# Performance work log

Measured on AMD Instinct MI355X. Metric: run time of the kernel, lower is better.

The kernel has to match this reference:

```python
import jax, jax.numpy as jnp
from jax import lax
import numpy as np

D_MODEL = 4096
BATCH = 32
SEQ = 256
DEPTH = 2
DEC_BATCH = 8
DEC_SEQ = 1024
PAST_LEN = 512

GRID_W = 64
HEAD_DIM = 128
A_Q_HEADS = D_MODEL // (2 * HEAD_DIM)
A_KV_HEADS = A_Q_HEADS // 4
A_GROUPS = A_Q_HEADS // A_KV_HEADS
A_HALF_WIN = 128
A_BLOCK = 128
B_HEADS = D_MODEL // (2 * HEAD_DIM)
B_WIN_ROWS = 8
B_WIN_COLS = 16
A_WIDTH = A_Q_HEADS * HEAD_DIM
A_KV_WIDTH = A_KV_HEADS * HEAD_DIM
B_WIDTH = B_HEADS * HEAD_DIM
MIX_WIDTH = A_WIDTH + B_WIDTH
ATTN_SPLITS = (A_WIDTH, A_KV_WIDTH, A_KV_WIDTH, B_WIDTH, B_WIDTH, B_WIDTH, MIX_WIDTH)
ATTN_IN_WIDTH = sum(ATTN_SPLITS)
POOL_WINDOWS = (2, 4, 8, 16)
N_POOL_GROUPS = 4
POOL_WIDTH = D_MODEL
POOL_GROUP = POOL_WIDTH // N_POOL_GROUPS
ROPE_BASE = 10000.0
NORM_EPS = 1e-6
NEG_INF = -1e30
N_ATTN_LAYERS = (DEPTH + 1) // 2
N_POOL_LAYERS = DEPTH // 2


F32 = jnp.float32


def rmsnorm(x, g):
    xf = x.astype(F32)
    y = xf * lax.rsqrt(jnp.mean(xf * xf, axis=-1, keepdims=True) + NORM_EPS) * g.astype(F32)
    return y.astype(x.dtype)


def split_cols(a, widths):
    idx = [int(i) for i in np.cumsum(widths)[:-1]]
    return jnp.split(a, idx, axis=-1)


def axial_rope(n):
    t = jnp.arange(n)
    quarter = HEAD_DIM // 4
    inv_freq = ROPE_BASE ** (-jnp.arange(quarter, dtype=F32) / quarter)
    ang_r = (t // GRID_W).astype(F32)[:, None] * inv_freq
    ang_c = (t % GRID_W).astype(F32)[:, None] * inv_freq
    ang = jnp.concatenate([ang_r, ang_r, ang_c, ang_c], axis=-1)
    return jnp.cos(ang), jnp.sin(ang)


def apply_rope(x, cos, sin):
    quarter = HEAD_DIM // 4
    xr = x.reshape(x.shape[:-1] + (2, 2, quarter))
    rot = jnp.stack([-xr[..., 1, :], xr[..., 0, :]], axis=-2).reshape(x.shape)
    out = x.astype(F32) * cos[None, :, None, :] + rot.astype(F32) * sin[None, :, None, :]
    return out.astype(x.dtype)


def dense_attention(q, k, v, sink):
    b, n, hq, _ = q.shape
    kv = k.shape[2]
    g = hq // kv
    qg = q.reshape(b, n, kv, g, HEAD_DIM)
    s = jnp.einsum('bqkgd,bjkd->bkgqj', qg, k).astype(F32) * (HEAD_DIM ** -0.5)
    if sink is not None:
        s_sink = jnp.broadcast_to(sink.astype(F32).reshape(kv, g, 1, 1), s.shape[:-1] + (1,))
        s = jnp.concatenate([s, s_sink], axis=-1)
    p = jax.nn.softmax(s, axis=-1)[..., :n].astype(v.dtype)
    o = jnp.einsum('bkgqj,bjkd->bqkgd', p, v)
    return o.reshape(b, n, hq * HEAD_DIM)


def window_attention(q, k, v, ck, cv, sink):
    b, n = q.shape[:2]
    nb = n // A_BLOCK
    ctx_len = ck.shape[1]
    span = 3 * A_BLOCK
    scale = HEAD_DIM ** -0.5

    def band(t):
        tp = jnp.pad(t, ((0, 0), (A_BLOCK, A_BLOCK), (0, 0), (0, 0)))
        tp = tp.reshape(b, nb + 2, A_BLOCK, A_KV_HEADS, HEAD_DIM)
        return jnp.concatenate([tp[:, :nb], tp[:, 1:nb + 1], tp[:, 2:]], axis=2)

    kb, vb = band(k), band(v)
    qb = q.reshape(b, nb, A_BLOCK, A_KV_HEADS, A_GROUPS, HEAD_DIM)
    s_win = jnp.einsum('bnqkgd,bnjkd->bkgnqj', qb, kb).astype(F32) * scale
    qpos = jnp.arange(n).reshape(nb, A_BLOCK)
    kpos = jnp.arange(nb)[:, None] * A_BLOCK - A_BLOCK + jnp.arange(span)[None, :]
    valid = ((jnp.abs(qpos[:, :, None] - kpos[:, None, :]) <= A_HALF_WIN)
             & (kpos[:, None, :] >= 0) & (kpos[:, None, :] < n))
    s_win = jnp.where(valid, s_win, NEG_INF)
    s_ctx = jnp.einsum('bnqkgd,bjkd->bkgnqj', qb, ck).astype(F32) * scale
    s_sink = jnp.broadcast_to(sink.astype(F32).reshape(A_KV_HEADS, A_GROUPS, 1, 1, 1),
                              s_win.shape[:-1] + (1,))
    p = jax.nn.softmax(jnp.concatenate([s_win, s_ctx, s_sink], axis=-1), axis=-1)
    p_win = p[..., :span].astype(v.dtype)
    p_ctx = p[..., span:span + ctx_len].astype(v.dtype)
    o = (jnp.einsum('bkgnqj,bnjkd->bnqkgd', p_win, vb)
         + jnp.einsum('bkgnqj,bjkd->bnqkgd', p_ctx, cv))
    return o.reshape(b, n, A_Q_HEADS * HEAD_DIM)


def neighbourhood_attention(q, k, v, ck, cv, rpb):
    b, n = q.shape[:2]
    rows = n // GRID_W
    wr = min(B_WIN_ROWS, rows)
    kw = wr * GRID_W
    scale = HEAD_DIM ** -0.5
    r = jnp.arange(rows)
    row_start = jnp.clip(r - wr // 2, 0, rows - wr)
    row_idx = row_start[:, None] + jnp.arange(wr)[None, :]

    def gather_rows(t):
        tg = t.reshape(b, rows, GRID_W, B_HEADS, HEAD_DIM)[:, row_idx]
        return tg.reshape(b, rows, kw, B_HEADS, HEAD_DIM)

    kg, vg = gather_rows(k), gather_rows(v)
    qg = q.reshape(b, rows, GRID_W, B_HEADS, HEAD_DIM)
    s_nb = jnp.einsum('brchd,brjhd->bhrcj', qg, kg).astype(F32) * scale
    col = jnp.arange(GRID_W)
    col_start = jnp.clip(col - B_WIN_COLS // 2, 0, GRID_W - B_WIN_COLS)
    key_col = jnp.broadcast_to(col, (wr, GRID_W)).reshape(kw)
    key_row = jnp.repeat(row_idx, GRID_W, axis=1)
    col_ok = ((key_col[None, :] >= col_start[:, None])
              & (key_col[None, :] < col_start[:, None] + B_WIN_COLS))
    dr = jnp.clip(key_row - r[:, None] + B_WIN_ROWS - 1, 0, 2 * B_WIN_ROWS - 2)
    dc = jnp.clip(key_col[None, :] - col[:, None] + B_WIN_COLS - 1, 0, 2 * B_WIN_COLS - 2)
    bias = rpb[:, dr[:, None, :], dc[None, :, :]].astype(F32)
    s_nb = jnp.where(col_ok[None, None, None], s_nb + bias[None], NEG_INF)
    s_ctx = jnp.einsum('brchd,bjhd->bhrcj', qg, ck).astype(F32) * scale
    p = jax.nn.softmax(jnp.concatenate([s_nb, s_ctx], axis=-1), axis=-1)
    p_nb = p[..., :kw].astype(v.dtype)
    p_ctx = p[..., kw:].astype(v.dtype)
    o = (jnp.einsum('bhrcj,brjhd->brchd', p_nb, vg)
         + jnp.einsum('bhrcj,bjhd->brchd', p_ctx, cv))
    return o.reshape(b, n, B_HEADS * HEAD_DIM)


def attn_project(h, w_in):
    b, n = h.shape[:2]
    qa, ka, va, qb, kb, vb, gate = split_cols(h @ w_in, ATTN_SPLITS)
    heads = lambda t, nh: t.reshape(b, n, nh, HEAD_DIM)
    return (heads(qa, A_Q_HEADS), heads(ka, A_KV_HEADS), heads(va, A_KV_HEADS),
            heads(qb, B_HEADS), heads(kb, B_HEADS), heads(vb, B_HEADS), gate)


def attn_layer_context(h, w_in, sink, w_out):
    qa, ka, va, qb, kb, vb, gate = attn_project(h, w_in)
    oa = dense_attention(qa, ka, va, sink)
    ob = dense_attention(qb, kb, vb, None)
    o = jnp.concatenate([oa, ob], axis=-1) * jax.nn.silu(gate)
    return o @ w_out, ka, va, kb, vb


def attn_layer_latent(h, w_in, sink, rpb, w_out, ck_a, cv_a, ck_b, cv_b):
    qa, ka, va, qb, kb, vb, gate = attn_project(h, w_in)
    cos, sin = axial_rope(h.shape[1])
    qa = apply_rope(qa, cos, sin)
    ka = apply_rope(ka, cos, sin)
    oa = window_attention(qa, ka, va, ck_a, cv_a, sink)
    ob = neighbourhood_attention(qb, kb, vb, ck_b, cv_b, rpb)
    o = jnp.concatenate([oa, ob], axis=-1) * jax.nn.silu(gate)
    return o @ w_out


def pool_mixer(h, w_in, w_grp, scale, w_out):
    b, n = h.shape[:2]
    u, gate = jnp.split(h @ w_in, 2, axis=-1)
    ug = u.reshape(b, n, N_POOL_GROUPS, POOL_GROUP)
    cs = jnp.concatenate([jnp.zeros((b, 1, N_POOL_GROUPS, POOL_GROUP), F32),
                          jnp.cumsum(ug.astype(F32), axis=1)], axis=1)
    half = jnp.array(POOL_WINDOWS, dtype=jnp.int32) // 2
    t = jnp.arange(n)[:, None]
    lo = jnp.clip(t - half[None, :], 0, n)
    hi = jnp.clip(t + half[None, :], 0, n)
    gi = jnp.arange(N_POOL_GROUPS)[None, :]
    mean = (cs[:, hi, gi] - cs[:, lo, gi]) / (hi - lo).astype(F32)[None, :, :, None]
    pooled = mean.astype(u.dtype) - ug
    y = jnp.einsum('bngc,gcd->bngd', pooled, w_grp).reshape(b, n, POOL_WIDTH) * scale
    return (y * jax.nn.silu(gate)) @ w_out


def setup_inputs(seed: int = 0) -> dict:
    key = jax.random.key(seed)
    ks = jax.random.split(key, 20)
    nrm = lambda k, shape, s: jax.random.normal(k, shape, F32) * s
    d = D_MODEL
    return {
        'x_prompt': nrm(ks[0], (BATCH, SEQ, d), 1.0),
        'x_sample': nrm(ks[1], (DEC_BATCH, DEC_SEQ, d), 1.0),
        'c': nrm(ks[2], (DEC_BATCH, d), 1.0),
        'cache_a_k': nrm(ks[3], (DEC_BATCH, N_ATTN_LAYERS, PAST_LEN, A_KV_HEADS, HEAD_DIM), 1.0),
        'cache_a_v': nrm(ks[4], (DEC_BATCH, N_ATTN_LAYERS, PAST_LEN, A_KV_HEADS, HEAD_DIM), 1.0),
        'cache_b_k': nrm(ks[5], (DEC_BATCH, N_ATTN_LAYERS, PAST_LEN, B_HEADS, HEAD_DIM), 1.0),
        'cache_b_v': nrm(ks[6], (DEC_BATCH, N_ATTN_LAYERS, PAST_LEN, B_HEADS, HEAD_DIM), 1.0),
        'c_ctx': nrm(ks[7], (d,), 1.0),
        'w_ada': nrm(ks[8], (DEPTH, d, 3 * d), 0.5 * d ** -0.5),
        'b_ada': nrm(ks[9], (DEPTH, 3 * d), 0.02),
        'norm_g': 1.0 + nrm(ks[10], (DEPTH, d), 0.02),
        'w_in_attn': nrm(ks[11], (N_ATTN_LAYERS, d, ATTN_IN_WIDTH), d ** -0.5),
        'a_sink': nrm(ks[12], (N_ATTN_LAYERS, A_Q_HEADS), 0.5),
        'b_rpb': nrm(ks[13], (N_ATTN_LAYERS, B_HEADS, 2 * B_WIN_ROWS - 1, 2 * B_WIN_COLS - 1), 0.1),
        'w_out_attn': nrm(ks[14], (N_ATTN_LAYERS, MIX_WIDTH, d), MIX_WIDTH ** -0.5),
        'w_in_pool': nrm(ks[15], (N_POOL_LAYERS, d, 2 * POOL_WIDTH), d ** -0.5),
        'w_grp_pool': nrm(ks[16], (N_POOL_LAYERS, N_POOL_GROUPS, POOL_GROUP, POOL_GROUP), POOL_GROUP ** -0.5),
        'pool_scale': 1.0 + nrm(ks[17], (N_POOL_LAYERS, POOL_WIDTH), 0.02),
        'w_out_pool': nrm(ks[18], (N_POOL_LAYERS, POOL_WIDTH, d), POOL_WIDTH ** -0.5),
        'final_g': 1.0 + nrm(ks[19], (d,), 0.02),
    }

# ... rest of the reference not shown
```

## Files before the change

kernel.hip:

```cpp
#include <hip/hip_runtime.h>
#include <cstdio>
#include <cstdint>

#ifndef MK_N_LAUNCHES
#define MK_N_LAUNCHES 1
#endif

namespace pg8 {
#define PG8_LAS __attribute__((address_space(3)))
typedef unsigned short bf16_t;
typedef short bf16x8 __attribute__((ext_vector_type(8)));
typedef float f32x4 __attribute__((ext_vector_type(4)));
typedef unsigned u32x4 __attribute__((ext_vector_type(4)));
typedef int i32x4 __attribute__((ext_vector_type(4)));
typedef int i32x8 __attribute__((ext_vector_type(8)));
constexpr int BM = 256, BK = 64, HALF = 128, HTB = HALF * BK * 2  , STAGE_BYTES = 8 * HTB, NXCD = 8, WGM = 4;

__host__ __device__ __forceinline__ int lds_byte(int r, int c) { const int st = (r >> 4) * 2 + (c >> 5), rr = r & 15, cc = c & 31, ob = rr * 64 + cc * 2; return st * 1024 + (ob ^ (((ob >> 9) & 1) << 5)); }
__host__ __device__ __forceinline__ void stage_rc(int b, int& R, int& C) { const int st = b / 1024, sb = b % 1024, swz = sb ^ (((sb >> 9) & 1) << 5); R = (st >> 1) * 16 + swz / 64; C = (st & 1) * 32 + (swz % 64) / 2; }
__host__ __device__ __forceinline__ int perm32(int rho) { const int n = rho >> 4, i = rho & 15; return 8 * (i >> 2) + 4 * n + (i & 3); }

struct Unit { int pm, pn; };
struct Gemm { const bf16_t* A; const bf16_t* Bt; int M, N, K, lda, ldb, agrp, bgrp; };

// ... 254 lines not shown
        PG8_WAIT_V(4); PG8_BAR;
        PG8_STAGE(PG8_SB(1, 0), cB + kstep, voffB); PG8_STAGE(PG8_SA(1, 0), cA + kstep, voffA); PG8_STAGE(PG8_SB(1, 1), cB + hstepB + kstep, voffB);
        PG8_WAIT_V(6); PG8_BAR;
    }
    for (;;) {
        const bool has_next = S.next(ui + 1, nxt);
        const char* nA = has_next ? (const char*)g.A + (size_t)nxt.pm * tstepA + (g.agrp ? (size_t)(nxt.pn / g.agrp) * K * ES : (size_t)0) : cA; const char* nB = has_next ? (const char*)g.Bt + (size_t)nxt.pn * tstepB + (g.bgrp ? (size_t)(nxt.pm / g.bgrp) * K * ES : (size_t)0) : cB;
        for (int t = 0; t < nt; t += 2) {
            const bool last = (t == nt - 2);
            const char* a1 = cA + (size_t)(t + 1) * kstep;
            const char* a2 = last ? nA : cA + (size_t)(t + 2) * kstep; const char* b2 = last ? nB : cB + (size_t)(t + 2) * kstep;
            const char* a3 = a2 + kstep; const char* b3 = b2 + kstep;
            if (last && has_next) S.a_ready(nxt);
            if constexpr (SP2) {
            PG8_LDB(B0, 0, 0); PG8_LDB(B1, 0, 1); PG8_SCHED; PG8_LDA(At, 0, 0); PG8_STAGE(PG8_SA(1, 1), a1 + hstepA, voffA);
            PG8_WAIT_V(8); PG8_WAIT_L(0); PG8_BAR; PG8_MMA(0, 0, At, B0); PG8_MMA(0, 1, At, B1); PG8_BAR; PG8_SCHED;
            PG8_LDA(At, 0, 1); PG8_STAGE(PG8_SB(0, 0), b2, voffB); PG8_STAGE(PG8_SB(0, 1), b2 + hstepB, voffB); PG8_STAGE(PG8_SA(0, 0), a2, voffA);
            PG8_WAIT_V(8); PG8_WAIT_L(0); PG8_BAR; PG8_MMA(1, 0, At, B0); PG8_MMA(1, 1, At, B1); PG8_BAR; PG8_SCHED;
            PG8_LDB(B0, 1, 0); PG8_LDB(B1, 1, 1); PG8_SCHED; PG8_LDA(At, 1, 0); PG8_STAGE(PG8_SA(0, 1), a2 + hstepA, voffA);
            PG8_WAIT_V(8); PG8_WAIT_L(0); PG8_BAR; PG8_MMA(0, 0, At, B0); PG8_MMA(0, 1, At, B1); PG8_BAR; PG8_SCHED;
            PG8_LDA(At, 1, 1); PG8_STAGE(PG8_SB(1, 0), b3, voffB); PG8_STAGE(PG8_SB(1, 1), b3 + hstepB, voffB); PG8_STAGE(PG8_SA(1, 0), a3, voffA);
            PG8_WAIT_V(8); PG8_WAIT_L(0); PG8_BAR; PG8_MMA(1, 0, At, B0); PG8_MMA(1, 1, At, B1); PG8_BAR; PG8_SCHED;
            } else {
            PG8_LDB(B0, 0, 0); PG8_SCHED; PG8_LDA(At, 0, 0); PG8_STAGE(PG8_SA(1, 1), a1 + hstepA, voffA);
            PG8_WAIT_L(8); PG8_BAR; PG8_WAIT_L(0); PG8_MMA(0, 0, At, B0); PG8_BAR; PG8_SCHED;
            PG8_LDB(B1, 0, 1); PG8_STAGE(PG8_SB(0, 0), b2, voffB);
            PG8_BAR; PG8_WAIT_L(0); PG8_MMA(0, 1, At, B1); PG8_BAR;
            PG8_LDA(At, 0, 1); PG8_STAGE(PG8_SA(0, 0), a2, voffA);
            PG8_BAR; PG8_WAIT_L(0); PG8_MMA(1, 0, At, B0); PG8_BAR; PG8_SCHED;
            PG8_STAGE(PG8_SB(0, 1), b2 + hstepB, voffB);
            PG8_WAIT_V(6); PG8_BAR; PG8_MMA(1, 1, At, B1); PG8_BAR;
            PG8_LDB(B0, 1, 0); PG8_SCHED; PG8_LDA(At, 1, 0); PG8_STAGE(PG8_SA(0, 1), a2 + hstepA, voffA);
            PG8_WAIT_L(8); PG8_BAR; PG8_WAIT_L(0); PG8_MMA(0, 0, At, B0); PG8_BAR; PG8_SCHED;
            PG8_LDB(B1, 1, 1); PG8_STAGE(PG8_SB(1, 0), b3, voffB);
            PG8_BAR; PG8_WAIT_L(0); PG8_MMA(0, 1, At, B1); PG8_BAR;
            PG8_LDA(At, 1, 1); PG8_STAGE(PG8_SA(1, 0), a3, voffA);
            PG8_BAR; PG8_WAIT_L(0); PG8_MMA(1, 0, At, B0); PG8_BAR; PG8_SCHED;
            PG8_STAGE(PG8_SB(1, 1), b3 + hstepB, voffB);
            PG8_WAIT_V(6); PG8_BAR; PG8_MMA(1, 1, At, B1); PG8_BAR;
            }
        }
        if constexpr (ALIGN_EPI) { if (wr == 0) PG8_BAR; }
        if constexpr (F8) asm volatile("s_nop 15\n\ts_nop 15" ::: "memory");
        if constexpr (!Epi::AFTER_DRAIN) { E(acc, cur, wr, wc, fr, fq); S.done(cur); }
        if (!has_next) break;
#pragma unroll
        for (int a = 0; a < 2; ++a)
#pragma unroll
            for (int b = 0; b < 2; ++b)
#pragma unroll
                for (int m = 0; m < 4; ++m)
#pragma unroll
                    for (int n = 0; n < 2; ++n) acc[a][b][m][n] = (f32x4){0.f, 0.f, 0.f, 0.f};
        cur = nxt; cA = nA; cB = nB; ++ui;
        if constexpr (ALIGN_EPI) { if (wr == 1) PG8_BAR; }
    }
    PG8_WAIT_V(0);
    if constexpr (!ALIGN_EPI) { if (wr == 0) PG8_BAR; }
    PG8_BAR;
    if constexpr (Epi::AFTER_DRAIN) { E.fused(acc, cur, wr, wc, fr, fq, lds, wid, lane); S.done(cur); }
#undef PG8_SA
#undef PG8_SB
#undef PG8_STAGE
#undef PG8_LDA
#undef PG8_LDB
#undef PG8_MMA
#undef PG8_CAT
#undef PG8_WAIT_V
#undef PG8_WAIT_L
#undef PG8_BAR
#undef PG8_SCHED
}
}

namespace att {
typedef unsigned short bf16;
using bf16x8 = __attribute__((ext_vector_type(8))) short;
using s16x4  = __attribute__((ext_vector_type(4))) short;
using f32x16 = __attribute__((ext_vector_type(16))) float;
using u32x4  = __attribute__((ext_vector_type(4))) unsigned;
constexpr int HD_ = 128, NW = 8, QBLK = 32, KVBLK = 64, LDQ = 128  , LDO = 4096 + 128;
constexpr float SCALE = 0.088388347648318440f, INV_SCALE = 11.313708498984761f, THR = 8.f, NEG = -1e30f;
constexpr size_t SHM_V = KVBLK * HD_ * 2, SHM_K = KVBLK * HD_ * 2, OFF_WS = 2 * SHM_V + 2 * SHM_K, OFF_RPB = OFF_WS + NW * 64 * 4, OFF_STG = OFF_RPB + 3072, OFF_SINK = OFF_STG + NW * 32 * 272, SHM_ATTN = OFF_SINK + 64;
constexpr int STG_ROW = 272, STG_WAVE = 32 * STG_ROW;
#define KSWZ(row, colB) ((row) * 256 + ((colB) ^ (((row) & 7) << 4)))
#define SBAR() __builtin_amdgcn_sched_barrier(0)
__device__ __forceinline__ int crow(int r, int hi) { return (r & 3) + 8 * (r >> 2) + 4 * hi; }
__device__ __forceinline__ unsigned cvtpk(float lo, float hi) { unsigned r; asm volatile("v_cvt_pk_bf16_f32 %0, %1, %2" : "=v"(r) : "v"(lo), "v"(hi)); return r; }

struct Unit {
    const bf16* q;
    const bf16* kc; const bf16* vc; int nctx;
    const bf16* kl; const bf16* vl;
    int nt;
    int mask;
    int qpos0, kpos0;
    int has_sink, sink_i;
    const float* rpb;
    const bf16* gate; unsigned char* out;
};

__device__ __forceinline__ void partialSM(f32x16& p0, f32x16& p1, float& m_reg, float& mn, float& alpha) {
    constexpr float C = SCALE * 1.4426950408889634f;
    float pmax = p0[0];
#pragma unroll
    for (int r = 1; r < 16; ++r) pmax = fmaxf(pmax, p0[r]);
#pragma unroll
    for (int r = 0; r < 16; ++r) pmax = fmaxf(pmax, p1[r]);
    { auto rr = __builtin_amdgcn_permlane32_swap(__float_as_uint(pmax), __float_as_uint(pmax), false, false);
      pmax = fmaxf(__uint_as_float(rr[0]), __uint_as_float(rr[1])); }
    if (__builtin_expect(__all(pmax - m_reg <= THR / SCALE), 1)) { mn = m_reg; alpha = 1.f; }
    else { mn = fmaxf(m_reg, pmax); alpha = __builtin_amdgcn_exp2f((m_reg - mn) * C); m_reg = mn; }
    const float mnC = -mn * C;
#pragma unroll
    for (int r = 0; r < 16; ++r) p0[r] = fmaf(p0[r], C, mnC);
#pragma unroll
    for (int r = 0; r < 16; ++r) p1[r] = fmaf(p1[r], C, mnC);
#pragma unroll
    for (int r = 0; r < 16; ++r) p0[r] = __builtin_amdgcn_exp2f(p0[r]);
}
__device__ __forceinline__ void finishSM(f32x16& p0, f32x16& p1, float alpha, float& l_reg, bf16x8& pa0, bf16x8& pa1, bf16x8& pa2, bf16x8& pa3) {
#pragma unroll
    for (int r = 0; r < 16; ++r) p1[r] = __builtin_amdgcn_exp2f(p1[r]);
    float ps = 0;
#pragma unroll
    for (int r = 0; r < 16; ++r) ps += p0[r];
#pragma unroll
    for (int r = 0; r < 16; ++r) ps += p1[r];
    { auto rr = __builtin_amdgcn_permlane32_swap(__float_as_uint(ps), __float_as_uint(ps), false, false);
      ps = __uint_as_float(rr[0]) + __uint_as_float(rr[1]); }
    l_reg = l_reg * alpha + ps;
#define ATT_PK4(P, BASE, OUT) do { unsigned a0 = cvtpk(P[BASE + 0], P[BASE + 1]), a1 = cvtpk(P[BASE + 2], P[BASE + 3]);   \
    unsigned b0 = cvtpk(P[BASE + 4], P[BASE + 5]), b1 = cvtpk(P[BASE + 6], P[BASE + 7]);                              \
    auto r0 = __builtin_amdgcn_permlane32_swap(a0, b0, false, false); auto r1 = __builtin_amdgcn_permlane32_swap(a1, b1, false, false); \
    u32x4 w = {r0[0], r1[0], r0[1], r1[1]}; OUT = *reinterpret_cast<bf16x8*>(&w); } while (0)
    ATT_PK4(p0, 0, pa0); ATT_PK4(p0, 8, pa1); ATT_PK4(p1, 0, pa2); ATT_PK4(p1, 8, pa3);
#undef ATT_PK4
}
__device__ __forceinline__ void qkt(f32x16& p0, f32x16& p1, const char* Ks, const bf16x8* qr, int r32, int hi) {
    p0 = f32x16{}; p1 = f32x16{};
#pragma unroll
    for (int d0 = 0; d0 < 8; ++d0) { const int cb = (d0 * 16 + hi * 8) * 2;
        const bf16x8 b0 = *reinterpret_cast<const bf16x8*>(Ks + KSWZ(r32, cb));
        const bf16x8 b1 = *reinterpret_cast<const bf16x8*>(Ks + KSWZ(32 + r32, cb));
        p0 = __builtin_amdgcn_mfma_f32_32x32x16_bf16(b0, qr[d0], p0, 0, 0, 0);
        p1 = __builtin_amdgcn_mfma_f32_32x32x16_bf16(b1, qr[d0], p1, 0, 0, 0); }
}
__device__ __forceinline__ int v_st(int k, int c) { const int kk = (k & ~0xC) | ((k & 4) << 1) | ((k & 8) >> 1); return ((kk >> 3) * 4 + (c >> 5)) * 512 + ((kk & 7) * 32 + (c & 31)) * 2; }
__device__ __forceinline__ int v_rd_base(int lane) { return ((lane & 3) << 3) | (((lane >> 2) & 3) << 6) | (((lane >> 4) & 1) << 5) | (((lane >> 5) & 1) << 8); }
constexpr int v_rd_off(int d0, int ks, int half) { return d0 * 512 + ks * 4096 + half * 2048; }
template <int OFF> __device__ __forceinline__ s16x4 tr_read(int vb) {
    s16x4 r; asm volatile("ds_read_b64_tr_b16 %0, %1 offset:%2" : "=&v"(r) : "v"(vb), "i"(OFF) : "memory"); return r;
}
template <int D0> __device__ __forceinline__ void pv_one(f32x16& od, int vb, bf16x8 pa0, bf16x8 pa1, bf16x8 pa2, bf16x8 pa3) {
    const s16x4 l0 = tr_read<v_rd_off(D0, 0, 0)>(vb), h0 = tr_read<v_rd_off(D0, 0, 1)>(vb), l1 = tr_read<v_rd_off(D0, 1, 0)>(vb), h1 = tr_read<v_rd_off(D0, 1, 1)>(vb);
    const s16x4 l2 = tr_read<v_rd_off(D0, 2, 0)>(vb), h2 = tr_read<v_rd_off(D0, 2, 1)>(vb), l3 = tr_read<v_rd_off(D0, 3, 0)>(vb), h3 = tr_read<v_rd_off(D0, 3, 1)>(vb);
    asm volatile("s_waitcnt lgkmcnt(0)" ::: "memory"); SBAR();
#define ATT_PK(L, H) (bf16x8){L[0], L[1], L[2], L[3], H[0], H[1], H[2], H[3]}
    od = __builtin_amdgcn_mfma_f32_32x32x16_bf16(pa0, ATT_PK(l0, h0), od, 0, 0, 0);
    od = __builtin_amdgcn_mfma_f32_32x32x16_bf16(pa1, ATT_PK(l1, h1), od, 0, 0, 0);
    od = __builtin_amdgcn_mfma_f32_32x32x16_bf16(pa2, ATT_PK(l2, h2), od, 0, 0, 0);
    od = __builtin_amdgcn_mfma_f32_32x32x16_bf16(pa3, ATT_PK(l3, h3), od, 0, 0, 0);
#undef ATT_PK
}
__device__ __forceinline__ void pv_d0(f32x16* o, int vb, bf16x8 pa0, bf16x8 pa1, bf16x8 pa2, bf16x8 pa3) {
    pv_one<0>(o[0], vb, pa0, pa1, pa2, pa3); pv_one<1>(o[1], vb, pa0, pa1, pa2, pa3); pv_one<2>(o[2], vb, pa0, pa1, pa2, pa3); pv_one<3>(o[3], vb, pa0, pa1, pa2, pa3);
}
__device__ __forceinline__ void apply_mask(f32x16& p0, f32x16& p1, const Unit& u, int j, int wid, int r32, int hi, const float* rpb_l) {
    if (u.mask == 0 || j < u.nctx) return;
    const int jl = j - u.nctx;
    asm volatile("" : "+v"(r32), "+v"(hi));
    if (u.mask == 1) {
        const int qw0 = u.qpos0 + wid * QBLK, k0 = u.kpos0 + jl * KVBLK;
        if (qw0 + 31 - k0 <= 128 && k0 + 63 - qw0 <= 128) return;
        if (qw0 - (k0 + 63) > 128 || k0 - (qw0 + 31) > 128) {
#pragma unroll
            for (int r = 0; r < 16; ++r) { p0[r] = NEG; p1[r] = NEG; }
            return; }
        const int dl = qw0 + r32 - k0 - 4 * hi + 128;
#pragma unroll
        for (int r = 0; r < 16; ++r) { const int kc0 = (r & 3) + 8 * (r >> 2);
            p0[r] = (unsigned)(dl - kc0) > 256u ? NEG : p0[r]; p1[r] = (unsigned)(dl - kc0 - 32) > 256u ? NEG : p1[r]; }
    } else {
        const int rq = u.qpos0 + (wid >> 1), kr = u.kpos0 + jl;
        const int rs = rq - 4 < 0 ? 0 : (rq - 4 > 8 ? 8 : rq - 4);
        if (kr < rs || kr >= rs + 8) {
#pragma unroll
            for (int r = 0; r < 16; ++r) { p0[r] = NEG; p1[r] = NEG; }
            return; }
        const int c = (wid & 1) * 32 + r32, cs = c - 8 < 0 ? 0 : (c - 8 > 48 ? 48 : c - 8);
        const int lv = 4 * hi - cs;
        const float* tb = rpb_l + (kr - rq + 7) * 31 + (4 * hi - c + 15);
#pragma unroll
        for (int rg = 0; rg < 16; rg += 4) {
            float b0[4], b1[4];
#pragma unroll
            for (int e = 0; e < 4; ++e) { const int kc0 = ((rg + e) & 3) + 8 * ((rg + e) >> 2); b0[e] = tb[kc0]; b1[e] = tb[kc0 + 32]; }
#pragma unroll
            for (int e = 0; e < 4; ++e) { const int r = rg + e, kc0 = (r & 3) + 8 * (r >> 2);
                p0[r] = (unsigned)(kc0 + lv) < 16u ? p0[r] + b0[e] : NEG; p1[r] = (unsigned)(kc0 + 32 + lv) < 16u ? p1[r] + b1[e] : NEG; }
        }
    }
}

struct Regs { bf16x8 qr[8]; bf16x8 vs0[2], vs1[2], ks0[2], ks1[2]; float rpbv; u32x4 w[4]; unsigned char* wp; };
__device__ __forceinline__ void attn_flush(Regs& R) {
#pragma unroll
    for (int i = 0; i < 4; ++i) *reinterpret_cast<u32x4*>(R.wp + (size_t)i * 8 * LDO) = R.w[i];
}
template <int I> __device__ __forceinline__ void sload(const Unit& u, Regs& R, int j, int sr, int sc) {
    const bf16* kt_; const bf16* vt_; constexpr int ld_ = LDQ;
    if (j < u.nctx) { kt_ = u.kc + (size_t)j * KVBLK * LDQ; vt_ = u.vc + (size_t)j * KVBLK * LDQ; }
    else { kt_ = u.kl + (size_t)(j - u.nctx) * KVBLK * LDQ; vt_ = u.vl + (size_t)(j - u.nctx) * KVBLK * LDQ; }
    R.vs0[I] = *reinterpret_cast<const bf16x8*>(vt_ + (size_t)sr * ld_ + sc); R.vs1[I] = *reinterpret_cast<const bf16x8*>(vt_ + (size_t)(32 + sr) * ld_ + sc);
    R.ks0[I] = *reinterpret_cast<const bf16x8*>(kt_ + (size_t)sr * ld_ + sc); R.ks1[I] = *reinterpret_cast<const bf16x8*>(kt_ + (size_t)(32 + sr) * ld_ + sc);
}
__device__ __forceinline__ void attn_prefetch(const Unit& u, Regs& R) {
    int tid = threadIdx.x; asm volatile("" : "+v"(tid));
    const int wid = __builtin_amdgcn_readfirstlane(tid >> 6), lane = tid & 63, r32 = lane & 31, hi = lane >> 5, sr = tid >> 4, sc = (tid & 15) * 8;
    const bf16* Qw = u.q + (size_t)(wid * QBLK + r32) * LDQ + hi * 8;
#pragma unroll
    for (int d0 = 0; d0 < 8; ++d0) R.qr[d0] = *reinterpret_cast<const bf16x8*>(Qw + d0 * 16);
    sload<0>(u, R, 0, sr, sc); sload<1>(u, R, 1, sr, sc);
    R.rpbv = u.rpb[tid < 15 * 31 ? tid : 0];
}
__device__ __forceinline__ void attn_unit(const Unit& u, bool has_next, const Unit& nu, Regs& R, char* lds, bool has_prev) {
    int tid = threadIdx.x; asm volatile("" : "+v"(tid));
    const int wid = __builtin_amdgcn_readfirstlane(tid >> 6), lane = tid & 63, r32 = lane & 31, hi = lane >> 5;
    char* V_lds = lds; char* K_lds = lds + 2 * SHM_V;
    float* ws = (float*)(lds + OFF_WS) + wid * 64; float* li_l = ws; float* al_l = ws + 32;
    float* rpb_l = (float*)(lds + OFF_RPB + 256);
    if (u.mask == 2) { if (tid < 15 * 31) rpb_l[tid] = R.rpbv * INV_SCALE; }
    float m_reg = NEG, l_reg = 0; f32x16 o[4] = {};
    const int sr = tid >> 4, sc = (tid & 15) * 8, vst0 = v_st(sr, sc), vst1 = v_st(32 + sr, sc);
    const int vb0 = (int)(uintptr_t)V_lds + v_rd_base(lane);
#define ATT_SLOAD(i, j) sload<i>(u, R, (j), sr, sc)
#define ATT_SWRITE(b, i) do { *(bf16x8*)(V_lds + (b) * SHM_V + vst0) = R.vs0[i]; *(bf16x8*)(V_lds + (b) * SHM_V + vst1) = R.vs1[i]; const int kc_ = sc * 2;  \
    *(bf16x8*)(K_lds + (b) * SHM_K + KSWZ(sr, kc_)) = R.ks0[i]; *(bf16x8*)(K_lds + (b) * SHM_K + KSWZ(32 + sr, kc_)) = R.ks1[i]; } while (0)
#define ATT_SWAIT() asm volatile("s_waitcnt vmcnt(4)" ::: "memory")
#define ATT_RESC(a) do { if (__any((a) < 1.f)) { if (hi == 0) al_l[r32] = (a); asm volatile("s_waitcnt lgkmcnt(0)" ::: "memory"); \
    _Pragma("unroll") for (int d = 0; d < 4; ++d) _Pragma("unroll") for (int r = 0; r < 16; ++r) o[d][r] *= al_l[crow(r, hi)]; } } while (0)
    f32x16 pA0, pA1, pB0, pB1; float mnA, mnB, alA, alB; bf16x8 pa0, pa1, pa2, pa3; const int NT = u.nt;
    constexpr int SE = 0, SO = 1;
    ATT_SWRITE(0, SE);
    {
        const unsigned gl = (unsigned)(uintptr_t)(lds + OFF_STG) + (unsigned)wid * (unsigned)STG_WAVE;
#pragma unroll
        for (int t = 0; t < 8; ++t) { const int rr = 4 * t + (lane >> 4), c = (lane & 15) ^ (rr & 15); const unsigned voff = (unsigned)(((wid * QBLK + rr) * LDQ + c * 8) * 2);
            asm volatile("s_mov_b32 m0, %0\n\ts_nop 0\n\tglobal_load_lds_dwordx4 %1, %2" :: "s"(gl + t * 1024), "v"(voff), "s"(u.gate) : "memory"); }
    }
    ATT_SLOAD(SE, 2);
    if (has_prev) attn_flush(R);
    __syncthreads();
    qkt(pA0, pA1, K_lds, R.qr, r32, hi); apply_mask(pA0, pA1, u, 0, wid, r32, hi, rpb_l); partialSM(pA0, pA1, m_reg, mnA, alA);
    ATT_SWRITE(1, SO); __syncthreads();
    for (int j = 1; j + 1 < NT; j += 2) {
        SBAR(); qkt(pB0, pB1, K_lds + SHM_K, R.qr, r32, hi);
        finishSM(pA0, pA1, alA, l_reg, pa0, pa1, pa2, pa3); SBAR();
        ATT_SLOAD(SO, j + 2); SBAR();
        pv_d0(o, vb0, pa0, pa1, pa2, pa3); apply_mask(pB0, pB1, u, j, wid, r32, hi, rpb_l); partialSM(pB0, pB1, m_reg, mnB, alB);
        __syncthreads(); ATT_SWAIT(); ATT_SWRITE(0, SE);
        ATT_RESC(alB); __syncthreads();
        SBAR(); qkt(pA0, pA1, K_lds, R.qr, r32, hi);
        finishSM(pB0, pB1, alB, l_reg, pa0, pa1, pa2, pa3); SBAR();
        ATT_SLOAD(SE, j + 3 < NT ? j + 3 : NT - 1); SBAR();
        pv_d0(o, vb0 + (int)SHM_V, pa0, pa1, pa2, pa3); apply_mask(pA0, pA1, u, j + 1, wid, r32, hi, rpb_l); partialSM(pA0, pA1, m_reg, mnA, alA);
        __syncthreads(); ATT_SWAIT(); ATT_SWRITE(1, SO);
        ATT_RESC(alA); __syncthreads();
    }
    SBAR(); qkt(pB0, pB1, K_lds + SHM_K, R.qr, r32, hi);
    finishSM(pA0, pA1, alA, l_reg, pa0, pa1, pa2, pa3); SBAR();
    if (has_next) attn_prefetch(nu, R);
    SBAR();
    pv_d0(o, vb0, pa0, pa1, pa2, pa3); apply_mask(pB0, pB1, u, NT - 1, wid, r32, hi, rpb_l); partialSM(pB0, pB1, m_reg, mnB, alB);
    __syncthreads(); ATT_RESC(alB);
    finishSM(pB0, pB1, alB, l_reg, pa0, pa1, pa2, pa3); SBAR();
    u32x4 gA[4], gB[4];
    { const char* gs_ = lds + OFF_STG + wid * STG_WAVE;
#pragma unroll
      for (int i = 0; i < 4; ++i) { const int id = i * 64 + lane, row = id >> 3, ch = (id & 7) * 2;
          gA[i] = *reinterpret_cast<const u32x4*>(gs_ + row * 256 + ((ch ^ (row & 15)) << 4)); gB[i] = *reinterpret_cast<const u32x4*>(gs_ + row * 256 + (((ch + 1) ^ (row & 15)) << 4)); } }
    SBAR();
    pv_d0(o, vb0 + (int)SHM_V, pa0, pa1, pa2, pa3);
    if (u.has_sink) l_reg += __builtin_amdgcn_exp2f(((const float*)(lds + OFF_SINK))[u.sink_i] * 1.4426950408889634f - m_reg * (SCALE * 1.4426950408889634f));
    if (hi == 0) li_l[r32] = l_reg;
    asm volatile("s_waitcnt lgkmcnt(0)" ::: "memory");
    int hi_e = hi, r32_e = r32, lane_e = lane; asm volatile("" : "+v"(hi_e), "+v"(r32_e), "+v"(lane_e));
    char* stg = lds + OFF_STG + wid * STG_WAVE;
    typedef float f32x4e __attribute__((ext_vector_type(4)));
    f32x4e liv[4];
#pragma unroll
    for (int k4 = 0; k4 < 4; ++k4) liv[k4] = *reinterpret_cast<const f32x4e*>(li_l + 8 * k4 + 4 * hi_e);
#pragma unroll
    for (int r = 0; r < 16; ++r) { const int orow = crow(r, hi_e); const float rl = 8.0f * __builtin_amdgcn_rcpf(liv[r >> 2][r & 3]);
#pragma unroll
        for (int d0 = 0; d0 < 4; ++d0) *(bf16*)(stg + orow * STG_ROW + (d0 * 32 + r32_e) * 2) = (bf16)(cvtpk(o[d0][r] * rl, 0.f) & 0xffffu); }
    asm volatile("s_waitcnt lgkmcnt(0)" ::: "memory");
    unsigned char* ow = u.out + (size_t)(wid * QBLK) * LDO;
#pragma unroll
    for (int i = 0; i < 4; ++i) { const int id = i * 64 + lane_e, row = id >> 3, c16 = (id & 7) * 16;
        const u32x4 oA = *reinterpret_cast<const u32x4*>(stg + row * STG_ROW + c16 * 2), oB = *reinterpret_cast<const u32x4*>(stg + row * STG_ROW + c16 * 2 + 16);
        u32x4 w;
#pragma unroll
        for (int h2 = 0; h2 < 2; ++h2) { const u32x4 gv = h2 ? gB[i] : gA[i], ov = h2 ? oB : oA; float y[8];
            typedef float f32x2 __attribute__((ext_vector_type(2)));
#pragma unroll
            for (int e = 0; e < 4; ++e) { const f32x2 g = {__uint_as_float(gv[e] << 16), __uint_as_float(gv[e] & 0xffff0000u)}, o2 = {__uint_as_float(ov[e] << 16), __uint_as_float(ov[e] & 0xffff0000u)};
                const f32x2 t = g * -1.4426950408889634f; f32x2 d = {__builtin_amdgcn_exp2f(t.x), __builtin_amdgcn_exp2f(t.y)}; d = d + 1.0f;
                const f32x2 r = {__builtin_amdgcn_rcpf(d.x), __builtin_amdgcn_rcpf(d.y)}, yy = o2 * (g * r);
                y[2 * e] = yy.x; y[2 * e + 1] = yy.y; }
            int w0 = 0, w1 = 0;
            w0 = __builtin_amdgcn_cvt_pk_fp8_f32(y[0], y[1], w0, false); w0 = __builtin_amdgcn_cvt_pk_fp8_f32(y[2], y[3], w0, true);
            w1 = __builtin_amdgcn_cvt_pk_fp8_f32(y[4], y[5], w1, false); w1 = __builtin_amdgcn_cvt_pk_fp8_f32(y[6], y[7], w1, true);
            w[2 * h2] = (unsigned)w0; w[2 * h2 + 1] = (unsigned)w1; }
        R.w[i] = w; }
    R.wp = ow + (size_t)(lane_e >> 3) * LDO + (lane_e & 7) * 16;
#undef ATT_SLOAD
#undef ATT_SWRITE
#undef ATT_SWAIT
#undef ATT_RESC
}
#undef KSWZ
#undef SBAR
}

constexpr int D = 4096, NCTX = 8192, NLAT = 8192, M_TOK = NCTX + NLAT;
constexpr int CTX_B = 32, CTX_L = 256, LAT_B = 8, LAT_L = 1024, PAST = 512, GRID_W = 64;
constexpr int HD = 128, NIN = 13312, NPIN = 8192;
constexpr int LDA = D + 64, LDG = 1024 + 64, LD8 = D + 128;
constexpr int C_QA = 0, C_KA = 2048, C_VA = 2560, C_QB = 3072, C_KB = 5120, C_VB = 7168, C_GATE = 9216;
constexpr int NCOND = 9, NMOD = 3 * D;
constexpr int KSPLIT = 16;
constexpr float NORM_EPS = 1e-6f;
constexpr size_t OFF_Y = 0, OFF_NAK = (size_t)M_TOK * D, OFF_NAV = OFF_NAK + (size_t)NCTX * 512, OFF_NBK = OFF_NAV + (size_t)NCTX * 512, OFF_NBV = OFF_NBK + (size_t)NCTX * 2048, OUT_TOTAL = OFF_NBV + (size_t)NCTX * 2048;

constexpr size_t MiB = 1u << 20;
constexpr size_t WS_CTL = 0, CTL_ZERO_BYTES = 32768;
constexpr size_t WS_MODP = 1 * MiB;
constexpr size_t WS_MODF = 15 * MiB;
constexpr size_t WS_WIN = 16 * MiB;
constexpr size_t WS_WKV = 70 * MiB;
constexpr size_t WS_WOUT = 122 * MiB;
constexpr size_t WS_WPIN = 155 * MiB;
constexpr size_t WS_WGRP = 220 * MiB;
constexpr size_t WS_WPOUT = 229 * MiB;
constexpr size_t WS_CAK = 262 * MiB, WS_CAV = 266 * MiB, WS_CBK = 270 * MiB, WS_CBV = 286 * MiB;
constexpr size_t WS_H = 302 * MiB;
constexpr size_t WS_H16 = 370 * MiB;
constexpr size_t WS_QKVG = 436 * MiB;
constexpr size_t WS_ATT = 852 * MiB;
constexpr size_t WS_X1 = 982 * MiB;
constexpr size_t WS_X2 = 1110 * MiB;
constexpr size_t WS_WU = 1238 * MiB;
constexpr size_t WS_WQ = 1272 * MiB;
constexpr size_t WS_WQ2 = 1306 * MiB;
constexpr size_t WS_END = 1324 * MiB;
constexpr size_t WS_ROPE = 15 * MiB + 1015808;
constexpr size_t WS_SCL = 15 * MiB + 917504;
static_assert(WS_WIN + (size_t)NIN * LD8 <= WS_WKV && WS_WKV + (size_t)5120 * LDA * 2 <= WS_WOUT && WS_WOUT + (size_t)D * LD8 <= WS_WPIN && WS_WPIN + (size_t)NPIN * LDA * 2 <= WS_WGRP && WS_WGRP + (size_t)4096 * LDG * 2 <= WS_WPOUT && WS_WPOUT + (size_t)D * LDA * 2 <= WS_CAK, "weights map");
static_assert(WS_H + (size_t)M_TOK * LD8 <= WS_H16 && WS_H16 + (size_t)NCTX * LDA * 2 <= WS_QKVG && WS_H + (size_t)M_TOK * LDA * 2 <= WS_QKVG && WS_QKVG + (size_t)M_TOK * NIN * 2 <= WS_ATT && WS_ATT + (size_t)M_TOK * LDA * 2 <= WS_X1 && WS_X1 + (size_t)M_TOK * D * 2 <= WS_X2 && WS_X2 + (size_t)M_TOK * D * 2 <= WS_WU && WS_WU + (size_t)D * LDA * 2 <= WS_WQ && WS_WQ + (size_t)NPIN * LD8 <= WS_WQ2 && WS_WQ2 + (size_t)D * LD8 <= WS_END && WS_MODF + (size_t)2 * NCOND * NMOD * 4 <= WS_SCL && WS_SCL + (M_TOK + NPIN + D) * 4 <= 16 * MiB, "activation map");
constexpr int CW_TMO = 0, CW_CODE = 1, CW_BAR = 4096;

constexpr int NWAVES = 8, NTHREADS = NWAVES * 64;
constexpr int LDS_BYTES = 150528;
constexpr int RING_OFF = 0, RING_BYTES = LDS_BYTES - 512;
constexpr int ROPE_LDS_OFF = 131072;
constexpr int LDSCTL_OFF = RING_BYTES, MISC_OFF = LDSCTL_OFF + 320;
static_assert(8 * 16640 <= RING_BYTES && MISC_OFF + 128 <= LDS_BYTES && (int)att::SHM_ATTN <= RING_BYTES && ROPE_LDS_OFF + 2 * 64 * pg8::ROPE_LD * 4 <= RING_BYTES, "LDS map");

#define GAS __attribute__((address_space(1)))
#define LAS __attribute__((address_space(3)))
typedef unsigned short bf16;
typedef unsigned v4u __attribute__((ext_vector_type(4)));
typedef unsigned v2u __attribute__((ext_vector_type(2)));
typedef float f32x4 __attribute__((ext_vector_type(4)));
typedef GAS unsigned gu32;
#define RLX_AGENT __ATOMIC_RELAXED, __HIP_MEMORY_SCOPE_AGENT
#define LDS_WAIT() asm volatile("s_waitcnt lgkmcnt(0)" ::: "memory")
#define VM_WAIT() asm volatile("s_waitcnt vmcnt(0)" ::: "memory")
__device__ __forceinline__ unsigned f2bf(float f) { unsigned u = __builtin_bit_cast(unsigned, f); return (u + 0x7fffu + ((u >> 16) & 1u)) >> 16; }
__device__ __forceinline__ unsigned pk2(float lo, float hi) { unsigned r; asm("v_cvt_pk_bf16_f32 %0, %1, %2" : "=v"(r) : "v"(lo), "v"(hi)); return r; }
__device__ __forceinline__ float bflo(unsigned w) { return __uint_as_float(w << 16); }
__device__ __forceinline__ float bfhi(unsigned w) { return __uint_as_float(w & 0xffff0000u); }
__device__ __forceinline__ float silu(float x) { return x / (1.0f + __expf(-x)); }
constexpr size_t QBLK_STRIDE = (size_t)M_TOK * HD;
__device__ __forceinline__ size_t qoff(size_t row, int col) { return (size_t)(col >> 7) * QBLK_STRIDE + row * HD + (col & 127); }


constexpr float S8_W = 256.0f, S8_ATT = 8.0f, S8_H = 4.0f;
__device__ __forceinline__ unsigned pk4_i8(float a, float b, float c, float d) {
    unsigned r = 0;
    r = __builtin_amdgcn_cvt_pk_u8_f32(a + 128.0f, 0, r); r = __builtin_amdgcn_cvt_pk_u8_f32(b + 128.0f, 1, r); r = __builtin_amdgcn_cvt_pk_u8_f32(c + 128.0f, 2, r); r = __builtin_amdgcn_cvt_pk_u8_f32(d + 128.0f, 3, r);
    return r ^ 0x80808080u;
}
__device__ __forceinline__ unsigned pk4_fp8(float a, float b, float c, float d) {
    int r = 0; r = __builtin_amdgcn_cvt_pk_fp8_f32(a, b, r, false); r = __builtin_amdgcn_cvt_pk_fp8_f32(c, d, r, true); return (unsigned)r;
}

// ... 632 lines not shown
```

Measured before the change: 2.706 ms.

## Transpose PV MFMA so each lane owns a query row, apply gate in registers

Swaps the A/B operands of the P·V MFMA so the output accumulator is laid out with one query row per lane. Rescale factors and the softmax denominator can then be applied directly from registers instead of going through LDS. The SiLU-gate multiply and fp8 packing move onto the register accumulators, with a compact fp8 staging buffer replacing the bf16 round trip. This removes several LDS writes, reads and waits in the epilogue, at the cost of a different gate-read pattern and explicit scheduling barriers.

```diff
diff --git a/kernel.hip b/kernel.hip
--- a/kernel.hip
+++ b/kernel.hip
@@ -360,7 +360,7 @@
 constexpr int HD_ = 128, NW = 8, QBLK = 32, KVBLK = 64, LDQ = 128  , LDO = 4096 + 128;
 constexpr float SCALE = 0.088388347648318440f, INV_SCALE = 11.313708498984761f, THR = 8.f, NEG = -1e30f;
 constexpr size_t SHM_V = KVBLK * HD_ * 2, SHM_K = KVBLK * HD_ * 2, OFF_WS = 2 * SHM_V + 2 * SHM_K, OFF_RPB = OFF_WS + NW * 64 * 4, OFF_STG = OFF_RPB + 3072, OFF_SINK = OFF_STG + NW * 32 * 272, SHM_ATTN = OFF_SINK + 64;
-constexpr int STG_ROW = 272, STG_WAVE = 32 * STG_ROW;
+constexpr int STG_ROW = 272, STG_WAVE = 32 * STG_ROW, YST_ROW = 144;
 #define KSWZ(row, colB) ((row) * 256 + ((colB) ^ (((row) & 7) << 4)))
 #define SBAR() __builtin_amdgcn_sched_barrier(0)
 __device__ __forceinline__ int crow(int r, int hi) { return (r & 3) + 8 * (r >> 2) + 4 * hi; }
@@ -435,10 +435,10 @@
     const s16x4 l2 = tr_read<v_rd_off(D0, 2, 0)>(vb), h2 = tr_read<v_rd_off(D0, 2, 1)>(vb), l3 = tr_read<v_rd_off(D0, 3, 0)>(vb), h3 = tr_read<v_rd_off(D0, 3, 1)>(vb);
     asm volatile("s_waitcnt lgkmcnt(0)" ::: "memory"); SBAR();
 #define ATT_PK(L, H) (bf16x8){L[0], L[1], L[2], L[3], H[0], H[1], H[2], H[3]}
-    od = __builtin_amdgcn_mfma_f32_32x32x16_bf16(pa0, ATT_PK(l0, h0), od, 0, 0, 0);
-    od = __builtin_amdgcn_mfma_f32_32x32x16_bf16(pa1, ATT_PK(l1, h1), od, 0, 0, 0);
-    od = __builtin_amdgcn_mfma_f32_32x32x16_bf16(pa2, ATT_PK(l2, h2), od, 0, 0, 0);
-    od = __builtin_amdgcn_mfma_f32_32x32x16_bf16(pa3, ATT_PK(l3, h3), od, 0, 0, 0);
+    od = __builtin_amdgcn_mfma_f32_32x32x16_bf16(ATT_PK(l0, h0), pa0, od, 0, 0, 0);
+    od = __builtin_amdgcn_mfma_f32_32x32x16_bf16(ATT_PK(l1, h1), pa1, od, 0, 0, 0);
+    od = __builtin_amdgcn_mfma_f32_32x32x16_bf16(ATT_PK(l2, h2), pa2, od, 0, 0, 0);
+    od = __builtin_amdgcn_mfma_f32_32x32x16_bf16(ATT_PK(l3, h3), pa3, od, 0, 0, 0);
 #undef ATT_PK
 }
 __device__ __forceinline__ void pv_d0(f32x16* o, int vb, bf16x8 pa0, bf16x8 pa1, bf16x8 pa2, bf16x8 pa3) {
@@ -506,7 +506,6 @@
     int tid = threadIdx.x; asm volatile("" : "+v"(tid));
     const int wid = __builtin_amdgcn_readfirstlane(tid >> 6), lane = tid & 63, r32 = lane & 31, hi = lane >> 5;
     char* V_lds = lds; char* K_lds = lds + 2 * SHM_V;
-    float* ws = (float*)(lds + OFF_WS) + wid * 64; float* li_l = ws; float* al_l = ws + 32;
     float* rpb_l = (float*)(lds + OFF_RPB + 256);
     if (u.mask == 2) { if (tid < 15 * 31) rpb_l[tid] = R.rpbv * INV_SCALE; }
     float m_reg = NEG, l_reg = 0; f32x16 o[4] = {};
@@ -516,8 +515,7 @@
 #define ATT_SWRITE(b, i) do { *(bf16x8*)(V_lds + (b) * SHM_V + vst0) = R.vs0[i]; *(bf16x8*)(V_lds + (b) * SHM_V + vst1) = R.vs1[i]; const int kc_ = sc * 2;  \
     *(bf16x8*)(K_lds + (b) * SHM_K + KSWZ(sr, kc_)) = R.ks0[i]; *(bf16x8*)(K_lds + (b) * SHM_K + KSWZ(32 + sr, kc_)) = R.ks1[i]; } while (0)
 #define ATT_SWAIT() asm volatile("s_waitcnt vmcnt(4)" ::: "memory")
-#define ATT_RESC(a) do { if (__any((a) < 1.f)) { if (hi == 0) al_l[r32] = (a); asm volatile("s_waitcnt lgkmcnt(0)" ::: "memory"); \
-    _Pragma("unroll") for (int d = 0; d < 4; ++d) _Pragma("unroll") for (int r = 0; r < 16; ++r) o[d][r] *= al_l[crow(r, hi)]; } } while (0)
+#define ATT_RESC(a) do { if (__any((a) < 1.f)) { _Pragma("unroll") for (int d = 0; d < 4; ++d) _Pragma("unroll") for (int r = 0; r < 16; ++r) o[d][r] *= (a); } } while (0)
     f32x16 pA0, pA1, pB0, pB1; float mnA, mnB, alA, alB; bf16x8 pa0, pa1, pa2, pa3; const int NT = u.nt;
     constexpr int SE = 0, SO = 1;
     ATT_SWRITE(0, SE);
@@ -553,45 +551,48 @@
     pv_d0(o, vb0, pa0, pa1, pa2, pa3); apply_mask(pB0, pB1, u, NT - 1, wid, r32, hi, rpb_l); partialSM(pB0, pB1, m_reg, mnB, alB);
     __syncthreads(); ATT_RESC(alB);
     finishSM(pB0, pB1, alB, l_reg, pa0, pa1, pa2, pa3); SBAR();
-    u32x4 gA[4], gB[4];
-    { const char* gs_ = lds + OFF_STG + wid * STG_WAVE;
-#pragma unroll
-      for (int i = 0; i < 4; ++i) { const int id = i * 64 + lane, row = id >> 3, ch = (id & 7) * 2;
-          gA[i] = *reinterpret_cast<const u32x4*>(gs_ + row * 256 + ((ch ^ (row & 15)) << 4)); gB[i] = *reinterpret_cast<const u32x4*>(gs_ + row * 256 + (((ch + 1) ^ (row & 15)) << 4)); } }
+    typedef unsigned u32x2 __attribute__((ext_vector_type(2)));
+    u32x2 g8[16];
+    { const char* gs_ = lds + OFF_STG + wid * STG_WAVE + r32 * 256 + hi * 8; const int rx = r32 & 15;
+#pragma unroll
+      for (int c = 0; c < 16; ++c) g8[c] = *reinterpret_cast<const u32x2*>(gs_ + ((c ^ rx) << 4)); }
     SBAR();
     pv_d0(o, vb0 + (int)SHM_V, pa0, pa1, pa2, pa3);
     if (u.has_sink) l_reg += __builtin_amdgcn_exp2f(((const float*)(lds + OFF_SINK))[u.sink_i] * 1.4426950408889634f - m_reg * (SCALE * 1.4426950408889634f));
-    if (hi == 0) li_l[r32] = l_reg;
-    asm volatile("s_waitcnt lgkmcnt(0)" ::: "memory");
+    const float rl = 8.0f * __builtin_amdgcn_rcpf(l_reg);
     int hi_e = hi, r32_e = r32, lane_e = lane; asm volatile("" : "+v"(hi_e), "+v"(r32_e), "+v"(lane_e));
     char* stg = lds + OFF_STG + wid * STG_WAVE;
-    typedef float f32x4e __attribute__((ext_vector_type(4)));
-    f32x4e liv[4];
-#pragma unroll
-    for (int k4 = 0; k4 < 4; ++k4) liv[k4] = *reinterpret_cast<const f32x4e*>(li_l + 8 * k4 + 4 * hi_e);
-#pragma unroll
-    for (int r = 0; r < 16; ++r) { const int orow = crow(r, hi_e); const float rl = 8.0f * __builtin_amdgcn_rcpf(liv[r >> 2][r & 3]);
-#pragma unroll
-        for (int d0 = 0; d0 < 4; ++d0) *(bf16*)(stg + orow * STG_ROW + (d0 * 32 + r32_e) * 2) = (bf16)(cvtpk(o[d0][r] * rl, 0.f) & 0xffffu); }
+    { typedef float f32x2 __attribute__((ext_vector_type(2)));
+      char* yw = stg + r32_e * YST_ROW + hi_e * 4;
+#pragma unroll
+      for (int d0 = 0; d0 < 4; ++d0) {
+        f32x2 g[8], o2[8], d[8];
+#pragma unroll
+        for (int p = 0; p < 8; ++p) { const unsigned gw = g8[d0 * 4 + (p >> 1)][p & 1]; g[p] = (f32x2){__uint_as_float(gw << 16), __uint_as_float(gw & 0xffff0000u)};
+            o2[p] = (f32x2){o[d0][2 * p] * rl, o[d0][2 * p + 1] * rl}; d[p] = g[p] * -1.4426950408889634f; }
+        SBAR();
+#pragma unroll
+        for (int p = 0; p < 8; ++p) d[p] = (f32x2){__builtin_amdgcn_exp2f(d[p].x), __builtin_amdgcn_exp2f(d[p].y)};
+        SBAR();
+#pragma unroll
+        for (int p = 0; p < 8; ++p) d[p] = d[p] + 1.0f;
+        SBAR();
+#pragma unroll
+        for (int p = 0; p < 8; ++p) d[p] = (f32x2){__builtin_amdgcn_rcpf(d[p].x), __builtin_amdgcn_rcpf(d[p].y)};
+        SBAR();
+#pragma unroll
+        for (int p = 0; p < 8; ++p) o2[p] = o2[p] * (g[p] * d[p]);
+        SBAR();
+#pragma unroll
+        for (int k = 0; k < 4; ++k) { int w0 = 0; w0 = __builtin_amdgcn_cvt_pk_fp8_f32(o2[2 * k].x, o2[2 * k].y, w0, false); w0 = __builtin_amdgcn_cvt_pk_fp8_f32(o2[2 * k + 1].x, o2[2 * k + 1].y, w0, true);
+            *reinterpret_cast<unsigned*>(yw + (d0 * 4 + k) * 8) = (unsigned)w0; }
+        SBAR();
+      } }
     asm volatile("s_waitcnt lgkmcnt(0)" ::: "memory");
     unsigned char* ow = u.out + (size_t)(wid * QBLK) * LDO;
 #pragma unroll
-    for (int i = 0; i < 4; ++i) { const int id = i * 64 + lane_e, row = id >> 3, c16 = (id & 7) * 16;
-        const u32x4 oA = *reinterpret_cast<const u32x4*>(stg + row * STG_ROW + c16 * 2), oB = *reinterpret_cast<const u32x4*>(stg + row * STG_ROW + c16 * 2 + 16);
-        u32x4 w;
-#pragma unroll
-        for (int h2 = 0; h2 < 2; ++h2) { const u32x4 gv = h2 ? gB[i] : gA[i], ov = h2 ? oB : oA; float y[8];
-            typedef float f32x2 __attribute__((ext_vector_type(2)));
-#pragma unroll
-            for (int e = 0; e < 4; ++e) { const f32x2 g = {__uint_as_float(gv[e] << 16), __uint_as_float(gv[e] & 0xffff0000u)}, o2 = {__uint_as_float(ov[e] << 16), __uint_as_float(ov[e] & 0xffff0000u)};
-                const f32x2 t = g * -1.4426950408889634f; f32x2 d = {__builtin_amdgcn_exp2f(t.x), __builtin_amdgcn_exp2f(t.y)}; d = d + 1.0f;
-                const f32x2 r = {__builtin_amdgcn_rcpf(d.x), __builtin_amdgcn_rcpf(d.y)}, yy = o2 * (g * r);
-                y[2 * e] = yy.x; y[2 * e + 1] = yy.y; }
-            int w0 = 0, w1 = 0;
-            w0 = __builtin_amdgcn_cvt_pk_fp8_f32(y[0], y[1], w0, false); w0 = __builtin_amdgcn_cvt_pk_fp8_f32(y[2], y[3], w0, true);
-            w1 = __builtin_amdgcn_cvt_pk_fp8_f32(y[4], y[5], w1, false); w1 = __builtin_amdgcn_cvt_pk_fp8_f32(y[6], y[7], w1, true);
-            w[2 * h2] = (unsigned)w0; w[2 * h2 + 1] = (unsigned)w1; }
-        R.w[i] = w; }
+    for (int i = 0; i < 4; ++i) { const int id = i * 64 + lane_e, row = id >> 3, c16 = (id & 7) * 16; R.w[i] = *reinterpret_cast<const u32x4*>(stg + row * YST_ROW + c16); }
+    asm volatile("s_waitcnt lgkmcnt(0)" ::: "memory");
     R.wp = ow + (size_t)(lane_e >> 3) * LDO + (lane_e & 7) * 16;
 #undef ATT_SLOAD
 #undef ATT_SWRITE
```

Measured after the change: 2.672 ms (median of 3 runs). Within noise of the previous version (-1.3%).
